# Kernel optimization log

Measured on AMD Instinct MI355X. Metric: run time of the kernel, lower is better.

Reference implementation:

```python
"""Hybrid decoder trunk: DEPTH layers, each a single pre-norm mixer sub-layer whose mixing width is split into
parallel head groups (Hymba-style): HGRN2 gated linear recurrence (state expansion), S5 complex-diagonal
state-space layer, and differential attention with partial rotary. Each branch carries a Mamba-style SiLU
gate path. One combined input projection, one output projection, residual add, final RMSNorm.

Inputs: x (BATCH, SEQ, D_MODEL) float32 plus per-layer parameters stacked on a leading DEPTH axis.
Output: (BATCH, SEQ, D_MODEL).
"""
import math
import jax, jax.numpy as jnp
from jax import lax
import numpy as np

D_MODEL = 1024
BATCH = 2
SEQ = 8192
DEPTH = 2

D_MIX = D_MODEL
HGRN_WIDTH = D_MIX // 4
HGRN_HEAD_DIM = 64
HGRN_HEADS = HGRN_WIDTH // HGRN_HEAD_DIM
HGRN_CHUNK = 16
LB_FLOOR = 1e-30
S5_WIDTH = D_MIX // 4
S5_GROUP = 16
S5_GROUPS = S5_WIDTH // S5_GROUP
S5_STATE = 64
S5_DT_MIN = 1e-3
S5_DT_MAX = 1e-1
ATTN_WIDTH = D_MIX - HGRN_WIDTH - S5_WIDTH
DIFF_HEAD_DIM = 64
DIFF_V_DIM = 2 * DIFF_HEAD_DIM
DIFF_HEADS = ATTN_WIDTH // DIFF_V_DIM
ROPE_DIM = DIFF_HEAD_DIM // 4
ROPE_THETA = 500000.0
Q_BLOCK = 128
MASK_VALUE = -1e30
EPS = 1e-6
D_IN = 4 * HGRN_WIDTH + 2 * S5_WIDTH + 4 * ATTN_WIDTH


def _in_splits():
    sizes = [HGRN_WIDTH] * 4 + [S5_WIDTH] * 2 + [ATTN_WIDTH] * 4
    return [int(v) for v in np.cumsum(sizes)[:-1]]


def rmsnorm(x, w):
    xf = x.astype(jnp.float32)
    return xf * lax.rsqrt(jnp.mean(xf * xf, axis=-1, keepdims=True) + EPS) * w.astype(jnp.float32)


def hgrn2_mixer(q, f_raw, v, lb, g_norm_w):
    """q, f_raw, v: (B,S,HGRN_WIDTH); lb: (HGRN_WIDTH,) lower bound. Returns (B,S,HGRN_WIDTH)."""
    b, s, _ = q.shape
    n = s // HGRN_CHUNK
    q = jax.nn.silu(q)
    log_f = jnp.logaddexp(jnp.log(jnp.maximum(lb, LB_FLOOR)), jnp.log1p(-lb) + jax.nn.log_sigmoid(f_raw))
    k = -jnp.expm1(log_f)

    def to_chunks(t):
        return t.reshape(b, n, HGRN_CHUNK, HGRN_HEADS, HGRN_HEAD_DIM).transpose(0, 3, 1, 2, 4)

    qc, kc, vc, lfc = to_chunks(q), to_chunks(k), to_chunks(v), to_chunks(log_f)
    cum = jnp.cumsum(lfc, axis=3)
    causal = jnp.tril(jnp.ones((HGRN_CHUNK, HGRN_CHUNK), dtype=bool))[:, :, None]
    rel = cum[..., :, None, :] - cum[..., None, :, :]
    decay = jnp.where(causal, jnp.exp(jnp.where(causal, rel, 0.0)), 0.0)
    scores = jnp.einsum('bhntd,bhnsd,bhntsd->bhnts', qc, kc, decay)
    o_intra = jnp.einsum('bhnts,bhnsv->bhntv', scores, vc)
    last = cum[..., -1:, :]
    chunk_upd = jnp.einsum('bhnsd,bhnsv->bhndv', kc * jnp.exp(last - cum), vc)
    chunk_decay = jnp.exp(last[..., 0, :])

    def step(state, inp):
        dec, upd = inp
        return dec[..., None] * state + upd, state

    init = jnp.zeros((b, HGRN_HEADS, HGRN_HEAD_DIM, HGRN_HEAD_DIM), jnp.float32)
    _, prev = lax.scan(step, init, (jnp.moveaxis(chunk_decay, 2, 0), jnp.moveaxis(chunk_upd, 2, 0)))
    prev = jnp.moveaxis(prev, 0, 2)
    o_inter = jnp.einsum('bhntd,bhndv->bhntv', qc * jnp.exp(cum), prev)
    o = (o_intra + o_inter).transpose(0, 2, 3, 1, 4).reshape(b, s, HGRN_HEADS, HGRN_HEAD_DIM)
    o = rmsnorm(o, g_norm_w)
    return o.reshape(b, s, HGRN_WIDTH)


def s5_mixer(u, a_re, a_im, b_re, b_im, c_re, c_im, log_dt, d_skip, glu_w, glu_b):
    """u: (B,S,S5_WIDTH). Complex-diagonal SSM per group of 16 channels, ZOH discretisation."""
    bsz, s, _ = u.shape
    ug = u.reshape(bsz, s, S5_GROUPS, S5_GROUP)
    dt = jnp.exp(log_dt)[:, None]
    mag = jnp.exp(dt * a_re)
    ab_re = mag * jnp.cos(dt * a_im)
    ab_im = mag * jnp.sin(dt * a_im)
    den = a_re * a_re + a_im * a_im
    num_re = ab_re - 1.0
    num_im = ab_im
    z_re = (num_re * a_re + num_im * a_im) / den
    z_im = (num_im * a_re - num_re * a_im) / den
    bb_re = z_re[..., None] * b_re - z_im[..., None] * b_im
    bb_im = z_re[..., None] * b_im + z_im[..., None] * b_re
    bu_re = jnp.einsum('gpc,bsgc->bsgp', bb_re, ug)
    bu_im = jnp.einsum('gpc,bsgc->bsgp', bb_im, ug)
    at_re = jnp.broadcast_to(ab_re, bu_re.shape)
    at_im = jnp.broadcast_to(ab_im, bu_im.shape)

    def combine(left, right):
        a1r, a1i, b1r, b1i = left
        a2r, a2i, b2r, b2i = right
        return (a1r * a2r - a1i * a2i,
                a1r * a2i + a1i * a2r,
                a2r * b1r - a2i * b1i + b2r,
                a2r * b1i + a2i * b1r + b2i)

    _, _, x_re, x_im = lax.associative_scan(combine, (at_re, at_im, bu_re, bu_im), axis=1)
    y = jnp.einsum('gcp,bsgp->bsgc', c_re, x_re) - jnp.einsum('gcp,bsgp->bsgc', c_im, x_im)
    y = y.reshape(bsz, s, S5_WIDTH) + d_skip * u
    y = jax.nn.gelu(y)
    return y * jax.nn.sigmoid(y @ glu_w + glu_b)


def partial_rope(t, cos, sin):
    """t: (..., S, DIFF_HEAD_DIM); rotate the first ROPE_DIM dims."""
    half = ROPE_DIM // 2
    r1 = t[..., :half]
    r2 = t[..., half:ROPE_DIM]
    rot = jnp.concatenate([r1 * cos - r2 * sin, r2 * cos + r1 * sin], axis=-1)
    return jnp.concatenate([rot, t[..., ROPE_DIM:]], axis=-1)


def diff_attention(q, k, v, lam, lambda_init, subln_w):
    """q,k,v: (B,S,ATTN_WIDTH). Causal differential attention. Returns (B,S,ATTN_WIDTH)."""
    b, s, _ = q.shape
    pos = jnp.arange(s, dtype=jnp.float32)
    inv_freq = ROPE_THETA ** (-jnp.arange(0, ROPE_DIM, 2, dtype=jnp.float32) / ROPE_DIM)
    ang = pos[:, None] * inv_freq[None, :]
    cos, sin = jnp.cos(ang), jnp.sin(ang)
    q = q.reshape(b, s, DIFF_HEADS, 2, DIFF_HEAD_DIM).transpose(0, 2, 3, 1, 4)
    k = k.reshape(b, s, DIFF_HEADS, 2, DIFF_HEAD_DIM).transpose(0, 2, 3, 1, 4)
    v = v.reshape(b, s, DIFF_HEADS, DIFF_V_DIM).transpose(0, 2, 1, 3)
    q = partial_rope(q, cos, sin) * (DIFF_HEAD_DIM ** -0.5)
    k = partial_rope(k, cos, sin)
    outs = []
    for blk in range(s // Q_BLOCK):
        q0 = blk * Q_BLOCK
        kv_len = q0 + Q_BLOCK
        qb = q[:, :, :, q0:kv_len]
        sc = jnp.einsum('bhmqd,bhmkd->bhmqk', qb, k[:, :, :, :kv_len])
        mask = (q0 + jnp.arange(Q_BLOCK))[:, None] >= jnp.arange(kv_len)[None, :]
        p = jax.nn.softmax(jnp.where(mask, sc, MASK_VALUE), axis=-1)
        w = p[:, :, 0] - lam * p[:, :, 1]
        outs.append(jnp.einsum('bhqk,bhkv->bhqv', w, v[:, :, :kv_len]))
    o = jnp.concatenate(outs, axis=2)
    o = rmsnorm(o, subln_w) * (1.0 - lambda_init)
    return o.transpose(0, 2, 1, 3).reshape(b, s, ATTN_WIDTH)


def setup_inputs(seed: int = 0) -> dict:
    key = jax.random.key(seed)
    ks = jax.random.split(key, 22)
    nrm = jax.random.normal
    f32 = jnp.float32
    return {
        "x": nrm(ks[0], (BATCH, SEQ, D_MODEL), f32),
        "norm_w": 1.0 + 0.02 * nrm(ks[1], (DEPTH, D_MODEL), f32),
        "w_in": nrm(ks[2], (DEPTH, D_MODEL, D_IN), f32) * D_MODEL ** -0.5,
        "w_out": nrm(ks[3], (DEPTH, D_MIX, D_MODEL), f32) * D_MIX ** -0.5,
        "hgrn_lb_logits": nrm(ks[4], (DEPTH, HGRN_WIDTH), f32),
        "hgrn_norm_w": 1.0 + 0.02 * nrm(ks[5], (DEPTH, HGRN_HEAD_DIM), f32),
        "s5_a_re": -0.5 + 0.01 * nrm(ks[6], (DEPTH, S5_GROUPS, S5_STATE), f32),
        "s5_a_im": math.pi * jnp.arange(S5_STATE, dtype=f32) + 0.01 * nrm(ks[7], (DEPTH, S5_GROUPS, S5_STATE), f32),
        "s5_b_re": nrm(ks[8], (DEPTH, S5_GROUPS, S5_STATE, S5_GROUP), f32) * (2 * S5_GROUP) ** -0.5,
        "s5_b_im": nrm(ks[9], (DEPTH, S5_GROUPS, S5_STATE, S5_GROUP), f32) * (2 * S5_GROUP) ** -0.5,
        "s5_c_re": nrm(ks[10], (DEPTH, S5_GROUPS, S5_GROUP, S5_STATE), f32) * S5_STATE ** -0.5,
        "s5_c_im": nrm(ks[11], (DEPTH, S5_GROUPS, S5_GROUP, S5_STATE), f32) * S5_STATE ** -0.5,
        "s5_log_dt": jax.random.uniform(ks[12], (DEPTH, S5_GROUPS), f32, math.log(S5_DT_MIN), math.log(S5_DT_MAX)),
        "s5_d": nrm(ks[13], (DEPTH, S5_WIDTH), f32),
        "s5_glu_w": nrm(ks[14], (DEPTH, S5_WIDTH, S5_WIDTH), f32) * S5_WIDTH ** -0.5,
        "s5_glu_b": 0.01 * nrm(ks[15], (DEPTH, S5_WIDTH), f32),
        "diff_lq1": 0.1 * nrm(ks[16], (DEPTH, DIFF_HEAD_DIM), f32),
        "diff_lk1": 0.1 * nrm(ks[17], (DEPTH, DIFF_HEAD_DIM), f32),
        "diff_lq2": 0.1 * nrm(ks[18], (DEPTH, DIFF_HEAD_DIM), f32),
        "diff_lk2": 0.1 * nrm(ks[19], (DEPTH, DIFF_HEAD_DIM), f32),
        "diff_subln_w": 1.0 + 0.02 * nrm(ks[20], (DEPTH, DIFF_V_DIM), f32),
        "final_norm_w": 1.0 + 0.02 * nrm(ks[21], (D_MODEL,), f32),
    }


def reference(x, norm_w, w_in, w_out, hgrn_lb_logits, hgrn_norm_w, s5_a_re, s5_a_im, s5_b_re, s5_b_im,
              s5_c_re, s5_c_im, s5_log_dt, s5_d, s5_glu_w, s5_glu_b, diff_lq1, diff_lk1, diff_lq2, diff_lk2,
              diff_subln_w, final_norm_w):
    f32 = jnp.float32
    in_dtype = x.dtype
    h_res = x.astype(f32)
    lb_p = jax.nn.softmax(hgrn_lb_logits.astype(f32), axis=0)
    lb_all = jnp.cumsum(lb_p, axis=0) - lb_p[0:1]
    splits = _in_splits()
    for l in range(DEPTH):
        h = rmsnorm(h_res, norm_w[l])
        proj = h @ w_in[l].astype(f32)
        hq, hf, hi, hg, su, sg, aq, ak, av, ag = jnp.split(proj, splits, axis=-1)
        o_h = hgrn2_mixer(hq, hf, hi, lb_all[l], hgrn_norm_w[l]) * jax.nn.silu(hg)
        o_s = s5_mixer(su, s5_a_re[l].astype(f32), s5_a_im[l].astype(f32), s5_b_re[l].astype(f32),
                       s5_b_im[l].astype(f32), s5_c_re[l].astype(f32), s5_c_im[l].astype(f32),
                       s5_log_dt[l].astype(f32), s5_d[l].astype(f32), s5_glu_w[l].astype(f32),
                       s5_glu_b[l].astype(f32)) * jax.nn.silu(sg)
        lambda_init = 0.8 - 0.6 * math.exp(-0.3 * l)
        lam = (jnp.exp(jnp.sum(diff_lq1[l].astype(f32) * diff_lk1[l].astype(f32)))
               - jnp.exp(jnp.sum(diff_lq2[l].astype(f32) * diff_lk2[l].astype(f32))) + lambda_init)
        o_a = diff_attention(aq, ak, av, lam, lambda_init, diff_subln_w[l]) * jax.nn.silu(ag)
        mix = jnp.concatenate([o_h, o_s, o_a], axis=-1)
        h_res = h_res + mix @ w_out[l].astype(f32)
    return rmsnorm(h_res, final_norm_w).astype(in_dtype)
```

## Files before the change

kernel.hip:

```cpp
#include <hip/hip_runtime.h>
#include <hip/hip_cooperative_groups.h>
#include <cstdio>
#include <cstdint>
namespace pg8 {
#define PG8_LAS __attribute__((address_space(3)))
typedef unsigned short bf16_t;
typedef short bf16x8 __attribute__((ext_vector_type(8)));
typedef float f32x4 __attribute__((ext_vector_type(4)));
typedef unsigned u32x4 __attribute__((ext_vector_type(4)));
constexpr int BM = 256, BK = 64, HALF = 128, HTB = HALF * BK * 2  , STAGE_BYTES = 8 * HTB, NXCD = 8, WGM = 8;

__host__ __device__ __forceinline__ int lds_byte(int r, int c) { const int st = (r >> 4) * 2 + (c >> 5), rr = r & 15, cc = c & 31, ob = rr * 64 + cc * 2; return st * 1024 + (ob ^ (((ob >> 9) & 1) << 5)); }
__host__ __device__ __forceinline__ void stage_rc(int b, int& R, int& C) { const int st = b / 1024, sb = b % 1024, swz = sb ^ (((sb >> 9) & 1) << 5); R = (st >> 1) * 16 + swz / 64; C = (st & 1) * 32 + (swz % 64) / 2; }
__host__ __device__ __forceinline__ int perm32(int rho) { const int n = rho >> 4, i = rho & 15; return 8 * (i >> 2) + 4 * n + (i & 3); }

struct Unit { int pm, pn; };
struct Gemm { const bf16_t* A; const bf16_t* Bt; int M, N, K; };

struct StaticOrder {
    int nM, nN, nwg, G, c;
    __host__ __device__ void init(int M, int N, int G_, int c_) { nM = M / BM; nN = N / BM; nwg = nM * nN; G = G_; c = c_; }
    __host__ __device__ bool next(int i, Unit& u) const {
        const long L = (long)i * G + c; if (L >= nwg) return false;
        int wgid = (int)L; { const int q = nwg / NXCD, r = nwg % NXCD, xcd = wgid % NXCD, off = wgid / NXCD; wgid = (xcd < r ? xcd * (q + 1) : r * (q + 1) + (xcd - r) * q) + off; }
// ... 22 lines not shown
    __device__ __forceinline__ void operator()(const f32x4 (&acc)[2][2][4][2], const Unit& u, int wr, int wc, int fr, int fq) const {
        const int row0 = u.pm * BM + wr * 64 + fr; int colt = u.pn * BM; bf16_t* base = O;
        float sc = 1.f; if (split_cols) { const int t = colt / split_cols; base += (size_t)t * split_stride; colt -= t * split_cols; if (t == 0) sc = scale0; }
        const int col0 = colt + wc * 32 + 8 * fq, bcol0 = u.pn * BM + wc * 32 + 8 * fq;
        f32x4 bv[2][2];
#pragma unroll
        for (int bj = 0; bj < 2; ++bj)
#pragma unroll
            for (int n = 0; n < 2; ++n) bv[bj][n] = bias ? *(const f32x4*)(bias + bcol0 + bj * HALF + 4 * n) : (f32x4){0.f, 0.f, 0.f, 0.f};
#pragma unroll
        for (int ai = 0; ai < 2; ++ai)
#pragma unroll
            for (int m = 0; m < 4; ++m) { bf16_t* rowp = base + (size_t)(row0 + ai * HALF + m * 16) * ldc + col0;
#pragma unroll
                for (int bj = 0; bj < 2; ++bj) { f32x4 v0 = acc[ai][bj][m][0] + bv[bj][0], v1 = acc[ai][bj][m][1] + bv[bj][1];
                    if (ACT == 1) { f32x2 a = gelu_pk((f32x2){v0[0], v0[1]}), b = gelu_pk((f32x2){v0[2], v0[3]}), c = gelu_pk((f32x2){v1[0], v1[1]}), d = gelu_pk((f32x2){v1[2], v1[3]});
                        v0 = (f32x4){a.x, a.y, b.x, b.y}; v1 = (f32x4){c.x, c.y, d.x, d.y}; }
                    v0 = v0 * sc; v1 = v1 * sc; u32x4 w; w.x = cvt_pk_bf16(v0[0], v0[1]); w.y = cvt_pk_bf16(v0[2], v0[3]); w.z = cvt_pk_bf16(v1[0], v1[1]); w.w = cvt_pk_bf16(v1[2], v1[3]);
                    *(u32x4*)(rowp + bj * HALF) = w; } }
    }
};
__device__ __forceinline__ float bf2f(unsigned short h) { return __uint_as_float(((unsigned)h) << 16); }
#define WT_RSRC(base, bytes) __builtin_amdgcn_make_buffer_rsrc((void*)(base), 0, (int)(bytes), 0x00020000)
#define WT_ST16(rsrc, byteoff, v) __builtin_amdgcn_raw_buffer_store_b128((v), (rsrc), (unsigned)(byteoff), 0, 16)
__device__ __forceinline__ float sigm(float v) { return __builtin_amdgcn_rcpf(1.0f + __builtin_amdgcn_exp2f(-1.4426950408889634f * v)); }
struct EpiInProj {
    static constexpr bool PERM = true, AFTER_DRAIN = false;
    bf16_t* O; const float* rope; float qscale; const float* rowss; unsigned* sucnt;
    __device__ __forceinline__ void operator()(const f32x4 (&acc)[2][2][4][2], const Unit& u, int wr, int wc, int fr, int fq) const {
        const int row0 = u.pm * BM + wr * 64 + fr, col0 = u.pn * BM + wc * 32 + 8 * fq;
        const bool ropewave = (u.pn >= 6 && u.pn < 10) && ((wc & 1) == 0);
        const float sc = (u.pn == 6 || u.pn == 7) ? qscale : 1.f;
        const float sgn = (fq == 0) ? -1.f : 1.f;
        const bool pub = (u.pn == 4) || (u.pn == 1) || (u.pn == 2);
        const __amdgpu_buffer_rsrc_t orsrc = WT_RSRC(O, 16384u * 3584u * 2u);
#pragma unroll
        for (int ai = 0; ai < 2; ++ai)
#pragma unroll
            for (int m = 0; m < 4; ++m) {
                const int row = row0 + ai * HALF + m * 16;
                bf16_t* rowp = O + (size_t)row * 3584 + col0;
                const float scr = rowss ? sc * __builtin_amdgcn_rsqf(rowss[row] * (1.0f / 1024.0f) + 1e-6f) : sc;
                f32x4 cs[4];
                if (ropewave) { const float* rp = rope + (size_t)(row & 8191) * 16;
#pragma unroll
                    for (int k = 0; k < 4; ++k) cs[k] = *(const f32x4*)(rp + 4 * k); }
#pragma unroll
                for (int bj = 0; bj < 2; ++bj) {
                    f32x4 v0 = acc[ai][bj][m][0], v1 = acc[ai][bj][m][1];
                    if (ropewave) {
                        float v[8] = {v0[0], v0[1], v0[2], v0[3], v1[0], v1[1], v1[2], v1[3]};
#pragma unroll
                        for (int j = 0; j < 8; ++j) {
                            const float p = __shfl_xor(v[j], 16);
                            const float c = cs[j >> 1][(j & 1) * 2], s = cs[j >> 1][(j & 1) * 2 + 1];
                            const float nv = v[j] * c + sgn * p * s;
                            v[j] = (fq < 2) ? nv : v[j];
                        }
                        v0 = (f32x4){v[0], v[1], v[2], v[3]}; v1 = (f32x4){v[4], v[5], v[6], v[7]};
                    }
                    v0 = v0 * scr; v1 = v1 * scr;
                    u32x4 w; w.x = cvt_pk_bf16(v0[0], v0[1]); w.y = cvt_pk_bf16(v0[2], v0[3]); w.z = cvt_pk_bf16(v1[0], v1[1]); w.w = cvt_pk_bf16(v1[2], v1[3]);
                    if (pub) WT_ST16(orsrc, ((size_t)row * 3584 + col0 + bj * HALF) * 2, w); else *(u32x4*)(rowp + bj * HALF) = w;
                }
                asm volatile("" ::: "memory");
            }
        if (pub) { asm volatile("s_waitcnt vmcnt(0)" ::: "memory"); if (fr == 0 && fq == 0) (void)__hip_atomic_fetch_add(sucnt + (u.pn == 4 ? 0 : 16), 1u, __ATOMIC_RELAXED, __HIP_MEMORY_SCOPE_AGENT); }
    }
};
template <bool NEXT> struct EpiRes {
    static constexpr bool PERM = false, AFTER_DRAIN = false;
    const float* base; float* out; float* rowss; const float* nw; bf16_t* XN;
    __device__ __forceinline__ void operator()(const f32x4 (&acc)[2][2][4][2], const Unit& u, int wr, int wc, int fr, int fq) const {
        typedef unsigned u32x2 __attribute__((ext_vector_type(2)));
        const int col0 = u.pn * BM + wc * 32 + 4 * fq;
        f32x4 wv[2][2];
        if (NEXT) {
#pragma unroll
            for (int bj = 0; bj < 2; ++bj)
#pragma unroll
                for (int n = 0; n < 2; ++n) wv[bj][n] = *(const f32x4*)(nw + col0 + bj * HALF + n * 16);
        }
#pragma unroll
        for (int ai = 0; ai < 2; ++ai)
#pragma unroll
            for (int m = 0; m < 4; ++m) {
                const int row = u.pm * BM + ai * HALF + wr * 64 + m * 16 + fr;
                const size_t off = (size_t)row * 1024 + col0;
                float ss = 0.f;
#pragma unroll
                for (int bj = 0; bj < 2; ++bj)
#pragma unroll
                    for (int n = 0; n < 2; ++n) { const f32x4 bs = *(const f32x4*)(base + off + bj * HALF + n * 16); const f32x4 o = bs + acc[ai][bj][m][n]; *(f32x4*)(out + off + bj * HALF + n * 16) = o;
                        if (NEXT) { ss += (o[0] * o[0] + o[1] * o[1]) + (o[2] * o[2] + o[3] * o[3]); const f32x4 x = o * wv[bj][n];
                            u32x2 w; w.x = cvt_pk_bf16(x[0], x[1]); w.y = cvt_pk_bf16(x[2], x[3]); *(u32x2*)(XN + off + bj * HALF + n * 16) = w; } }
                if (NEXT) { ss += __shfl_xor(ss, 16); ss += __shfl_xor(ss, 32); if (fq == 0) atomicAdd(rowss + row, ss); }
                if (m & 1) asm volatile("" ::: "memory");
            }
    }
};
struct EpiResFinal {
    static constexpr bool PERM = false, AFTER_DRAIN = true;
    const float* base; float* out; float* rowss2; unsigned* cnt; const float* fw;
    __device__ __forceinline__ void operator()(const f32x4 (&)[2][2][4][2], const Unit&, int, int, int, int) const {}
    __device__ __forceinline__ void fused(f32x4 (&acc)[2][2][4][2], const Unit& u, int wr, int wc, int fr, int fq, PG8_LAS unsigned char*, int wid, int lane) const {
        const int col0 = u.pn * BM + wc * 32 + 4 * fq;
#pragma unroll
        for (int ai = 0; ai < 2; ++ai)
#pragma unroll
            for (int m = 0; m < 4; ++m) {
                const int row = u.pm * BM + ai * HALF + wr * 64 + m * 16 + fr;
                const size_t off = (size_t)row * 1024 + col0;
                float ss = 0.f;
#pragma unroll
                for (int bj = 0; bj < 2; ++bj)
#pragma unroll
                    for (int n = 0; n < 2; ++n) { const f32x4 o = *(const f32x4*)(base + off + bj * HALF + n * 16) + acc[ai][bj][m][n]; acc[ai][bj][m][n] = o;
                        ss += (o[0] * o[0] + o[1] * o[1]) + (o[2] * o[2] + o[3] * o[3]); }
                ss += __shfl_xor(ss, 16); ss += __shfl_xor(ss, 32);
                if (fq == 0) (void)__hip_atomic_fetch_add(rowss2 + row, ss, __ATOMIC_RELAXED, __HIP_MEMORY_SCOPE_AGENT);
                if (m & 1) asm volatile("" ::: "memory");
            }
        asm volatile("s_waitcnt vmcnt(0)" ::: "memory");
        __builtin_amdgcn_s_barrier(); asm volatile("" ::: "memory");
        if (wid == 0) {
            if (lane == 0) (void)__hip_atomic_fetch_add(cnt + u.pm, 1u, __ATOMIC_RELAXED, __HIP_MEMORY_SCOPE_AGENT);
            unsigned spins = 0;
            while ((unsigned)__builtin_amdgcn_readfirstlane(__hip_atomic_load(cnt + u.pm, __ATOMIC_RELAXED, __HIP_MEMORY_SCOPE_AGENT)) < 4u) { __builtin_amdgcn_s_sleep(4); if (++spins > (1u << 20)) break; }
            __builtin_amdgcn_fence(__ATOMIC_ACQUIRE, "agent");
            asm volatile("s_waitcnt vmcnt(0)" ::: "memory");
        }
        __builtin_amdgcn_s_barrier(); asm volatile("" ::: "memory");
        f32x4 wv[2][2];
#pragma unroll
        for (int bj = 0; bj < 2; ++bj)
#pragma unroll
            for (int n = 0; n < 2; ++n) wv[bj][n] = *(const f32x4*)(fw + col0 + bj * HALF + n * 16);
#pragma unroll
        for (int ai = 0; ai < 2; ++ai)
#pragma unroll
            for (int m = 0; m < 4; ++m) {
                const int row = u.pm * BM + ai * HALF + wr * 64 + m * 16 + fr;
                const size_t off = (size_t)row * 1024 + col0;
                const float rs = __builtin_amdgcn_rsqf(__hip_atomic_load(rowss2 + row, __ATOMIC_RELAXED, __HIP_MEMORY_SCOPE_AGENT) * (1.0f / 1024.0f) + 1e-6f);
#pragma unroll
                for (int bj = 0; bj < 2; ++bj)
#pragma unroll
                    for (int n = 0; n < 2; ++n) *(f32x4*)(out + off + bj * HALF + n * 16) = acc[ai][bj][m][n] * rs * wv[bj][n];
            }
    }
// ... 397 lines not shown
  __device__ __forceinline__ bool next(int i,AttnUnit&u)const{ if(i>=2)return false; const int s=vcu&15; u.bh=vcu>>4; u.qb=(i==0)?31-s:s; return true; }
  __device__ __forceinline__ void a_ready(const AttnUnit&)const{}
  __device__ __forceinline__ void done(const AttnUnit&)const{}
};
template<class Sched,int THRL=8> __device__ __forceinline__ void attn_phase(char*lds,const AttnTensors&T,const Sched&S){
  AttnUnit u;
  for(int i=0;S.next(i,u);++i){ S.a_ready(u); attn_unit<THRL>(u.bh>>3,u.bh&7,u.qb,T.Q,T.K,T.V,T.O,lds); S.done(u); }
}
#undef SBAR
#undef WAIT_BAR
}
namespace cg = cooperative_groups;
constexpr int NWAVES = 8;
constexpr int BATCH = 2, T = 8192, D = 1024, DIN = 3584, M = BATCH * T, DEPTH = 2;
constexpr float EPS = 1e-6f;
constexpr size_t MiB = 1u << 20;
constexpr size_t WS_CTL = 0;
constexpr size_t WS_TAB = 64 * 1024;
constexpr size_t WS_ROWSS = 128 * 1024;
constexpr size_t WS_ROWSS2 = 192 * 1024;
constexpr size_t WS_PCNT = 14336;
constexpr size_t WS_SUCNT = 15616;
constexpr size_t WS_SCNT = 14592;
constexpr size_t WS_WIN = 2 * MiB;
constexpr size_t WS_WOUT = 16 * MiB;
constexpr size_t WS_GLU = 20 * MiB;
constexpr size_t WS_ROPE = 20 * MiB + 512 * 1024;
constexpr size_t WS_S5A = 21 * MiB;
constexpr size_t WS_S5B = 21 * MiB + 64 * 1024;
constexpr size_t WS_S5C = 21 * MiB + 256 * 1024;
constexpr size_t WS_HU = 22 * MiB;
constexpr size_t WS_HA = 30 * MiB;
constexpr size_t WS_XLOC = 31 * MiB;
constexpr size_t WS_XN = 34 * MiB;
constexpr size_t WS_O = WS_XN;
constexpr size_t WS_PROJ = 66 * MiB;
constexpr size_t WS_MIX = 178 * MiB;
constexpr size_t WS_YG = 210 * MiB;
constexpr size_t WS_YGS = 218 * MiB;
constexpr size_t WS_END = 226 * MiB;
constexpr int LDS_BYTES = 147456, RING_BYTES = 131072;

#define GAS __attribute__((address_space(1)))
#define LAS __attribute__((address_space(3)))
typedef unsigned short bf16;
typedef unsigned v4u __attribute__((ext_vector_type(4)));
typedef unsigned v2u __attribute__((ext_vector_type(2)));
typedef float f32x4 __attribute__((ext_vector_type(4)));
typedef short bf16x8 __attribute__((ext_vector_type(8)));
#define LDS_WAIT() asm volatile("s_waitcnt lgkmcnt(0)" ::: "memory")
__device__ __forceinline__ unsigned f2bf(float f) { unsigned u = __builtin_bit_cast(unsigned, f); return (u + 0x7fffu + ((u >> 16) & 1u)) >> 16; }
__device__ __forceinline__ unsigned pk2(float lo, float hi) { return f2bf(lo) | (f2bf(hi) << 16); }
__device__ __forceinline__ float bflo(unsigned w) { return __uint_as_float(w << 16); }
__device__ __forceinline__ float bfhi(unsigned w) { return __uint_as_float(w & 0xffff0000u); }
__device__ __forceinline__ float bf1(bf16 h) { return __uint_as_float(((unsigned)h) << 16); }
__device__ __forceinline__ float sigmf(float v) { return __builtin_amdgcn_rcpf(1.0f + __builtin_amdgcn_exp2f(-1.4426950408889634f * v)); }
__device__ __forceinline__ float siluf(float v) { return v * sigmf(v); }
__device__ __forceinline__ float wave_sum(float v) {
#pragma unroll
    for (int o = 1; o < 64; o <<= 1) v += __shfl_xor(v, o);
    return v;
}
__device__ __forceinline__ void p0_transpose_item(const float* W, int K, int N, bf16* WT, LAS float* scr, int item, int lane) {
    const int nblk = N / 32, kb = item / nblk, nb = item % nblk, k0 = 64 * kb, n0 = 32 * nb;
#pragma unroll 8
    for (int i = 0; i < 32; ++i) { const int kk = 2 * i + (lane >> 5); scr[kk * 33 + (lane & 31)] = W[(size_t)(k0 + kk) * N + n0 + (lane & 31)]; }
    LDS_WAIT(); asm volatile("" ::: "memory");
    const int c = lane & 7;
#pragma unroll
    for (int j = 0; j < 4; ++j) { const int n = (lane >> 3) + 8 * j; const LAS float* s = scr + (8 * c) * 33 + n;
        v4u o; o.x = pk2(s[0 * 33], s[1 * 33]); o.y = pk2(s[2 * 33], s[3 * 33]); o.z = pk2(s[4 * 33], s[5 * 33]); o.w = pk2(s[6 * 33], s[7 * 33]);
        *(v4u*)(WT + (size_t)(n0 + n) * K + k0 + 8 * c) = o; }
    LDS_WAIT(); asm volatile("" ::: "memory");
}
template <bool OUTF> __device__ __forceinline__ void rms_row(const float* xrow, const float* w, bf16* orow, float* frow, int lane) {
    const f32x4* xr = (const f32x4*)xrow + lane; const f32x4* wr = (const f32x4*)w + lane;
    f32x4 v[4]; float s = 0.f;
#pragma unroll
    for (int j = 0; j < 4; ++j) { v[j] = xr[64 * j]; s += (v[j].x * v[j].x + v[j].y * v[j].y) + (v[j].z * v[j].z + v[j].w * v[j].w); }
    const float rs = 1.0f / sqrtf(wave_sum(s) * (1.f / D) + EPS);
#pragma unroll
    for (int j = 0; j < 4; ++j) { const f32x4 ww = wr[64 * j]; const f32x4 o = v[j] * rs * ww;
        if (OUTF) ((f32x4*)frow + lane)[64 * j] = o;
        else ((v2u*)orow + lane)[64 * j] = (v2u){pk2(o.x, o.y), pk2(o.z, o.w)}; }
}

typedef GAS unsigned gu32;
#define RLX_AGENT __ATOMIC_RELAXED, __HIP_MEMORY_SCOPE_AGENT
#define XB_TMO      128
#define XB_XCNT(j)  (256  + 64 * (j))
#define XB_XSUB(j)  (1280 + 64 * (j))
#define XB_XGEN(j)  (2304 + 64 * (j))
#define XB_TOP      3328
#define XB_TOPGEN   3392
#define XCD_BAR_WORDS 3456
#define XB_SPIN_CAP (1u << 18)

__device__ __forceinline__ unsigned xb_ld(unsigned* p)              { return __hip_atomic_load(p, __ATOMIC_RELAXED, __HIP_MEMORY_SCOPE_AGENT); }
__device__ __forceinline__ unsigned xb_add(unsigned* p, unsigned v) { return __hip_atomic_fetch_add(p, v, __ATOMIC_RELAXED, __HIP_MEMORY_SCOPE_AGENT); }
// ... 62 lines not shown
        const int e = ec >> 4, c = ec & 15;
        const int l = e >> 10, g = (e >> 6) & 15, p = e & 63;
        const double dt = (double)expf(in[12][l * 16 + g]);
        const double are = (double)in[6][e], aim = (double)in[7][e];
        const double mag = (double)expf((float)(dt * are));
        double tt = dt * aim * (1.0 / TWO_PI); tt -= __builtin_floor(tt);
        const float ang = (float)(tt * TWO_PI);
        const double abr = mag * (double)cosf(ang), abi = mag * (double)sinf(ang);
        const double den = are * are + aim * aim, nr = abr - 1.0, ni = abi;
        const double zr = (nr * are + ni * aim) / den, zi = (ni * are - nr * aim) / den;
        if (c == 0) {
            double pr = abr, pi = abi;
#pragma unroll
            for (int q = 0; q < 7; ++q) { const double r2 = pr * pr - pi * pi, i2 = 2.0 * pr * pi; pr = r2; pi = i2; }
            float* sa = (float*)(ws + WS_S5A) + (size_t)(l * 16 + g) * 256;
            sa[p] = (float)abr; sa[64 + p] = (float)abi; sa[128 + p] = (float)pr; sa[192 + p] = (float)pi;
        }
        bf16* bm = (bf16*)(ws + WS_S5B) + (size_t)(l * 16 + g) * 2048;
        const double br = in[8][(size_t)e * 16 + c], bi = in[9][(size_t)e * 16 + c];
        bm[p * 16 + c] = (bf16)f2bf((float)(zr * br - zi * bi)); bm[(64 + p) * 16 + c] = (bf16)f2bf((float)(zr * bi + zi * br));
        bf16* cm = (bf16*)(ws + WS_S5C) + (size_t)(l * 16 + g) * 2048;
        cm[c * 128 + p] = (bf16)f2bf(in[10][(size_t)(l * 16 + g) * 1024 + c * 64 + p]); cm[c * 128 + 64 + p] = (bf16)f2bf(-in[11][(size_t)(l * 16 + g) * 1024 + c * 64 + p]);
    }
}
__device__ __forceinline__ void prologue(const Args& a, LAS unsigned char* lds, int vcu, int G, int wave, int lane) {
    const bool defer_s5 = false;
    unsigned char* ws = a.ws;
    LAS float* scr = (LAS float*)(lds + wave * 16384);
    const int gw = vcu * NWAVES + wave, NGW = G * NWAVES;
    constexpr int I_IN = (D / 64) * (DIN / 32), I_OUT = (D / 64) * (D / 32), I_GLU = (256 / 64) * (256 / 32);
    constexpr int NITEMS = DEPTH * (I_IN + I_OUT + I_GLU);
    for (int it = gw; it < NITEMS; it += NGW) {
        int r = it; const int l = r / (I_IN + I_OUT + I_GLU); r -= l * (I_IN + I_OUT + I_GLU);
        if (r < I_IN) { p0_transpose_item(a.in[2] + (size_t)l * D * DIN, D, DIN, (bf16*)(ws + WS_WIN) + (size_t)l * DIN * D, scr, r, lane); continue; } r -= I_IN;
        if (r < I_OUT) { p0_transpose_item(a.in[3] + (size_t)l * D * D, D, D, (bf16*)(ws + WS_WOUT) + (size_t)l * D * D, scr, r, lane); continue; } r -= I_OUT;
        p0_transpose_item(a.in[14] + (size_t)l * 65536, 256, 256, (bf16*)(ws + WS_GLU) + (size_t)l * 65536, scr, r, lane);
    }
    for (int m = gw; m < M; m += 2 * NGW) {
        const int m2 = m + NGW; const bool has2 = m2 < M;
        const f32x4* x1 = (const f32x4*)(a.in[0] + (size_t)m * D) + lane; const f32x4* x2 = (const f32x4*)(a.in[0] + (size_t)(has2 ? m2 : m) * D) + lane; const f32x4* wr = (const f32x4*)a.in[1] + lane;
        f32x4 v1[4], v2[4]; float s1 = 0.f, s2 = 0.f;
#pragma unroll
        for (int j = 0; j < 4; ++j) { v1[j] = x1[64 * j]; v2[j] = x2[64 * j]; }
#pragma unroll
        for (int j = 0; j < 4; ++j) { s1 += (v1[j].x * v1[j].x + v1[j].y * v1[j].y) + (v1[j].z * v1[j].z + v1[j].w * v1[j].w); s2 += (v2[j].x * v2[j].x + v2[j].y * v2[j].y) + (v2[j].z * v2[j].z + v2[j].w * v2[j].w); }
        const float r1 = 1.0f / sqrtf(wave_sum(s1) * (1.f / D) + EPS), r2 = 1.0f / sqrtf(wave_sum(s2) * (1.f / D) + EPS);
#pragma unroll
        for (int j = 0; j < 4; ++j) { const f32x4 ww = wr[64 * j]; const f32x4 o1 = v1[j] * r1 * ww, o2 = v2[j] * r2 * ww;
            ((v2u*)((bf16*)(ws + WS_XN) + (size_t)m * D) + lane)[64 * j] = (v2u){pk2(o1.x, o1.y), pk2(o1.z, o1.w)};
            if (has2) ((v2u*)((bf16*)(ws + WS_XN) + (size_t)m2 * D) + lane)[64 * j] = (v2u){pk2(o2.x, o2.y), pk2(o2.z, o2.w)}; }
        if (lane == 0) { ((float*)(ws + WS_ROWSS))[m] = 0.f; ((float*)(ws + WS_ROWSS2))[m] = 0.f; if (has2) { ((float*)(ws + WS_ROWSS))[m2] = 0.f; ((float*)(ws + WS_ROWSS2))[m2] = 0.f; } }
    }
    const int gt = gw * 64 + lane, NGT = NGW * 64;
    const double TWO_PI = 6.283185307179586476925;
    for (int e = gt; e < 8192 * 8; e += NGT) {
        const int pos = e >> 3, i = e & 7;
        const double invf[8] = {1.0, 0.19392274474868576, 0.03760603093086393, 0.007292664737217109, 0.001414213562373095, 0.0002742481756762073, 5.318295896944988e-05, 1.031338537721246e-05};
        double inv = invf[0];
#pragma unroll
        for (int q = 1; q < 8; ++q) inv = (i == q) ? invf[q] : inv;
        double tt = (double)pos * inv * (1.0 / TWO_PI); tt -= __builtin_floor(tt);
        const float ang = (float)(tt * TWO_PI);
        float* rp = (float*)(ws + WS_ROPE) + (size_t)e * 2; rp[0] = cosf(ang); rp[1] = sinf(ang);
    }
    if (!defer_s5) s5_prep(a.in, ws, gt, NGT);
}

// ... 577 lines not shown
    const int lo = args.ph_lo, hi = args.ph_hi;
    volatile LAS unsigned* MISC = (volatile LAS unsigned*)(lds + LDS_BYTES - 256);
    if (tid < 32) MISC[tid] = 0u;
    __syncthreads();
    unsigned* barw = (unsigned*)(ws + WS_CTL);
    XcdBarrier bar; bar.bar = barw; bar.x = 0; bar.st = MISC + 8;
    int ph = 0;
#ifndef MK_DIS
#define MK_DIS 0
#endif
#define EN(bit) (!((MK_DIS >> (bit)) & 1))
#ifndef MK_REP
#define MK_REP 0
#endif
#define REPS(bit) for (int rep_ = 0; rep_ < 1 + ((MK_REP >> (bit)) & 1); ++rep_)
#define IN(k) (lo <= (k) && (k) < hi)
#define SEAM() do { if (IN(ph) && IN(ph + 1)) { xcd_barrier(bar); if ((MK_REP >> 10) & 1) xcd_barrier(bar); } ++ph; RELAUNDER(); } while (0)
    bf16* PROJ = (bf16*)(ws + WS_PROJ); bf16* XN = (bf16*)(ws + WS_XN); bf16* MIX = (bf16*)(ws + WS_MIX);
    const int NGW = G * NWAVES;
#define gw (vcu * NWAVES + wave)

    const float** tabw = (const float**)(ws + WS_TAB);
    bar = xcd_barrier_post(barw, MISC + 8);
    if (IN(ph) && EN(0)) { if (bx == 0) {
            if (tid == 0) {
#pragma unroll
                for (int i = 0; i < 22; ++i) tabw[i] = args.in[i]; } }
        REPS(0) { __syncthreads(); prologue(args, lds, vcu, G, wave, lane); } }
    const PA pa{(const float* const*)tabw, args.out, ws};
    if (lo < 0) grid.sync();
    SEAM();
    for (int layer = 0; layer < DEPTH; ++layer) {
        if (IN(ph) && EN(1)) REPS(1) {
            pg8::Gemm g{XN, (const bf16*)(ws + WS_WIN) + (size_t)layer * DIN * D, M, DIN, D}; pg8::StaticOrder S; S.init(M, DIN, G, bx);
            pg8::EpiInProj E{PROJ, (const float*)(ws + WS_ROPE), attn_body::C2, layer == 0 ? nullptr : (const float*)(ws + WS_ROWSS), (unsigned*)(ws + WS_SUCNT) + layer * 64};
            pg8::gemm_phase<pg8::EpiInProj, pg8::StaticOrder, PG8_ALIGN, PG8_SP2>(lds, g, S, E);
            if (G == 256 && bx >= 128) {
                __syncthreads();
                if (wave == 0) { unsigned* sucnt = (unsigned*)(ws + WS_SUCNT) + layer * 64; unsigned spins = 0;
                    while ((unsigned)__builtin_amdgcn_readfirstlane(__hip_atomic_load(sucnt, __ATOMIC_RELAXED, __HIP_MEMORY_SCOPE_AGENT)) < 512u) { __builtin_amdgcn_s_sleep(4); if (++spins > (1u << 22)) break; }
                    __builtin_amdgcn_fence(__ATOMIC_ACQUIRE, "agent"); asm volatile("s_waitcnt vmcnt(0)" ::: "memory"); }
                __syncthreads();
                RELAUNDER();
                for (int it = (bx - 128) * NWAVES + wave; it < 2048; it += 128 * NWAVES) s5_item<false>(pa, lds, layer, it, wave, lane);
            }
        }
        if (G == 256) { ++ph; RELAUNDER(); } else SEAM();
        if (IN(ph)) {
            if (G == 256) {
                __syncthreads();
                if (wave == 0) { unsigned* hcnt = (unsigned*)(ws + WS_SUCNT) + layer * 64 + 16; unsigned spins = 0;
                    while ((unsigned)__builtin_amdgcn_readfirstlane(__hip_atomic_load(hcnt, __ATOMIC_RELAXED, __HIP_MEMORY_SCOPE_AGENT)) < 1024u) { __builtin_amdgcn_s_sleep(4); if (++spins > (1u << 22)) break; }
                    __builtin_amdgcn_fence(__ATOMIC_ACQUIRE, "agent"); asm volatile("s_waitcnt vmcnt(0)" ::: "memory"); }
                __syncthreads();
            }
            if (EN(2) && G != 256) REPS(2) for (int it = gw; it < 2048; it += NGW) s5_item<false>(pa, lds, layer, it, wave, lane);
            RELAUNDER();
            if (EN(3)) REPS(3) for (int v = vcu; v < 256; v += G) hgrn_pair<false>(pa, lds, layer, v >> 5, v & 31, wave, lane);
            xcd_barrier(bar);
            unsigned* scnt = (unsigned*)(ws + WS_SCNT) + layer * 64;
            { unsigned ndone = 0;
              if (wave < 2) { for (int t2 = wave * G + vcu; t2 < 512; t2 += 2 * G) { hgrn_scan(pa, t2, lane); ++ndone; } }
              else if (wave == 2) { for (int t2 = vcu; t2 < 32; t2 += G) { s5_scan(pa, layer, t2, lane); ++ndone; } }
              if (ndone) { asm volatile("s_waitcnt vmcnt(0)" ::: "memory"); if (lane == 0) (void)__hip_atomic_fetch_add(scnt, ndone, __ATOMIC_RELAXED, __HIP_MEMORY_SCOPE_AGENT); } }
            __syncthreads();
            const attn_body::AttnTensors AT{(const attn_body::bf16*)PROJ, (const attn_body::bf16*)PROJ, (const attn_body::bf16*)PROJ, (attn_body::bf16*)(ws + WS_O)};
            if (EN(4)) REPS(4) for (int v = vcu; v < 256; v += G) { const attn_body::StaticOrder S(v); attn_body::attn_phase<attn_body::StaticOrder>((char*)lds_raw, AT, S); }
        }
        ++ph; RELAUNDER();
        if (IN(ph)) {
            __syncthreads();
            if (wave == 0) { unsigned* scnt = (unsigned*)(ws + WS_SCNT) + layer * 64; unsigned spins = 0;
                while ((unsigned)__builtin_amdgcn_readfirstlane(__hip_atomic_load(scnt, __ATOMIC_RELAXED, __HIP_MEMORY_SCOPE_AGENT)) < 544u) { __builtin_amdgcn_s_sleep(4); if (++spins > (1u << 22)) break; }
                __builtin_amdgcn_fence(__ATOMIC_ACQUIRE, "agent"); asm volatile("s_waitcnt vmcnt(0)" ::: "memory"); }
            __syncthreads();
            if (EN(5)) REPS(5) for (int it = gw; it < 2048; it += NGW) s5_item<true>(pa, lds, layer, it, wave, lane);
            RELAUNDER();
            if (EN(6)) REPS(6) for (int v = vcu; v < 256; v += G) { const int bh = v >> 5, s = v & 31; const HRaw r1 = hgrn_load<true>(pa, bh, s, wave, lane), r2 = hgrn_load<true>(pa, bh, 63 - s, wave, lane); hgrn_item2<true>(pa, lds, layer, bh, s, wave, lane, r1); hgrn_item2<true>(pa, lds, layer, bh, 63 - s, wave, lane, r2); }
        }
        SEAM();
        const int cb0 = (G > 64) ? 64 : 0;
        if (IN(ph) && bx >= cb0) {
            const float l1 = wave_sum(pa.in[16][layer * 64 + lane] * pa.in[17][layer * 64 + lane]), l2 = wave_sum(pa.in[18][layer * 64 + lane] * pa.in[19][layer * 64 + lane]);
            const float linit = (layer == 0) ? 0.2f : 0.35550906759096934f;
            const float lam = __expf(l1) - __expf(l2) + linit;
            if (EN(7)) REPS(7) { const int nw_ = (G - cb0) * NWAVES; int m = (bx - cb0) * NWAVES + wave;
                for (; m + 3 * nw_ < M; m += 4 * nw_) combine_rows<4>(pa, layer, lam, 1.f - linit, (size_t)m, (size_t)nw_, lane);
                for (; m < M; m += nw_) combine_rows<1>(pa, layer, lam, 1.f - linit, (size_t)m, 0, lane); }
        }
        if (IN(ph) && EN(8) && (bx < 64 || G <= 64)) REPS(8) {
            __syncthreads();
            int kglu = 256; asm volatile("" : "+s"(kglu));
            pg8::Gemm g{(const bf16*)(ws + WS_YG), (const bf16*)(ws + WS_GLU) + (size_t)layer * 65536, M, 256, kglu}; pg8::StaticOrder S; S.init(M, 256, G, bx);
            pg8::EpiGlu E{(const bf16*)(ws + WS_YGS), pa.in[15] + layer * 256, MIX};
            pg8::gemm_phase<pg8::EpiGlu, pg8::StaticOrder, PG8_ALIGN, PG8_SP2>(lds, g, S, E);
        }
        SEAM();
        if (IN(ph) && EN(9)) for (int rep_ = 0; rep_ < 1 + (((MK_REP >> 9) & 1) && layer == 0); ++rep_) {
            pg8::Gemm g{MIX, (const bf16*)(ws + WS_WOUT) + (size_t)layer * D * D, M, D, D}; pg8::StaticOrder S; S.init(M, D, G, bx);
            if (layer + 1 < DEPTH) { pg8::EpiRes<true> E{layer == 0 ? pa.in[0] : pa.out, pa.out, (float*)(ws + WS_ROWSS), pa.in[1] + (layer + 1) * D, XN};
                pg8::gemm_phase<pg8::EpiRes<true>, pg8::StaticOrder, PG8_ALIGN, PG8_SP2>(lds, g, S, E); }
            else if (G == 256) { pg8::EpiResFinal E{layer == 0 ? pa.in[0] : pa.out, pa.out, (float*)(ws + WS_ROWSS2), (unsigned*)(ws + WS_PCNT), pa.in[21]};
                pg8::gemm_phase<pg8::EpiResFinal, pg8::StaticOrder, false, PG8_SP2>(lds, g, S, E); }
            else { pg8::EpiRes<false> E{layer == 0 ? pa.in[0] : pa.out, pa.out, nullptr, nullptr, nullptr};
                pg8::gemm_phase<pg8::EpiRes<false>, pg8::StaticOrder, PG8_ALIGN, PG8_SP2>(lds, g, S, E); }
        }
        if (layer + 1 < DEPTH) { SEAM(); continue; }
        if (G == 256) break;
        SEAM();
        if (IN(ph)) {
            for (int m = gw; m < M; m += NGW) rms_row<true>(pa.out + (size_t)m * D, pa.in[21], nullptr, pa.out + (size_t)m * D, lane);
        }
    }
#undef IN
#undef SEAM
}
constexpr int N_PHASES = 1 + DEPTH * 5 + 1;

#ifndef MK_SPLIT
#define MK_SPLIT 0
#endif
extern "C" void kernel_launch(void* const* d_in, const int* in_sizes, int n_in, void* d_out, int out_size, void* d_ws, size_t ws_size, hipStream_t stream) {
    static int grid = 0;
    if (grid == 0) {
        if (n_in != 22 || in_sizes[0] != M * D || out_size != M * D || ws_size < WS_END) { fprintf(stderr, "kernel_launch: unexpected shapes (n_in %d, in0 %d, out %d, ws %zu)\n", n_in, n_in > 0 ? in_sizes[0] : -1, out_size, ws_size); grid = -1; return; }
        int dev = 0, cus = 0, per_cu = 0;
        hipGetDevice(&dev); hipDeviceGetAttribute(&cus, hipDeviceAttributeMultiprocessorCount, dev);
        hipFuncSetAttribute((const void*)hymba_fwd, hipFuncAttributeMaxDynamicSharedMemorySize, LDS_BYTES);
        hipOccupancyMaxActiveBlocksPerMultiprocessor(&per_cu, (const void*)hymba_fwd, NWAVES * 64, LDS_BYTES);
        (void)hipGetLastError();
        if (per_cu < 1) per_cu = 1;
        grid = cus * per_cu; if (grid > 256) grid = 256;
        fprintf(stderr, "kernel_launch: cus %d per_cu %d grid %d\n", cus, per_cu, grid);
    }
    if (grid < 0) return;
    Args a{};
    for (int i = 0; i < 22; ++i) a.in[i] = (const float*)d_in[i];
// ... 12 lines not shown
```

Baseline: 1.058 ms.

## Store inter-layer residual as bf16 and fold next-layer norm weight into W_in

The layer-0 residual output is now written only once, as a bf16 buffer that serves both as the next in-projection's A operand and as the final residual base. Previously it went to an fp32 output plus a separate normalized bf16 copy. The layer-1 RMSNorm weight is folded into the transposed in-projection weights at prep time, so the epilogue no longer multiplies by it. The early publish/spin-wait for the HGRN columns is dropped in favour of a plain grid seam. This cuts residual write and read traffic, but the fp32 residual path is now rounded to bf16, which costs accuracy, and the removed fine-grained overlap may add a full barrier.

```diff
diff --git a/kernel.hip b/kernel.hip
--- a/kernel.hip
+++ b/kernel.hip
@@ -78,7 +78,7 @@
         const bool ropewave = (u.pn >= 6 && u.pn < 10) && ((wc & 1) == 0);
         const float sc = (u.pn == 6 || u.pn == 7) ? qscale : 1.f;
         const float sgn = (fq == 0) ? -1.f : 1.f;
-        const bool pub = (u.pn == 4) || (u.pn == 1) || (u.pn == 2);
+        const bool pub = (u.pn == 4);
         const __amdgpu_buffer_rsrc_t orsrc = WT_RSRC(O, 16384u * 3584u * 2u);
 #pragma unroll
         for (int ai = 0; ai < 2; ++ai)
@@ -111,22 +111,15 @@
                 }
                 asm volatile("" ::: "memory");
             }
-        if (pub) { asm volatile("s_waitcnt vmcnt(0)" ::: "memory"); if (fr == 0 && fq == 0) (void)__hip_atomic_fetch_add(sucnt + (u.pn == 4 ? 0 : 16), 1u, __ATOMIC_RELAXED, __HIP_MEMORY_SCOPE_AGENT); }
+        if (pub) { asm volatile("s_waitcnt vmcnt(0)" ::: "memory"); if (fr == 0 && fq == 0) (void)__hip_atomic_fetch_add(sucnt, 1u, __ATOMIC_RELAXED, __HIP_MEMORY_SCOPE_AGENT); }
     }
 };
 template <bool NEXT> struct EpiRes {
     static constexpr bool PERM = false, AFTER_DRAIN = false;
-    const float* base; float* out; float* rowss; const float* nw; bf16_t* XN;
+    const float* base; float* out; float* rowss; const bf16_t* baseh; bf16_t* XN;
     __device__ __forceinline__ void operator()(const f32x4 (&acc)[2][2][4][2], const Unit& u, int wr, int wc, int fr, int fq) const {
         typedef unsigned u32x2 __attribute__((ext_vector_type(2)));
         const int col0 = u.pn * BM + wc * 32 + 4 * fq;
-        f32x4 wv[2][2];
-        if (NEXT) {
-#pragma unroll
-            for (int bj = 0; bj < 2; ++bj)
-#pragma unroll
-                for (int n = 0; n < 2; ++n) wv[bj][n] = *(const f32x4*)(nw + col0 + bj * HALF + n * 16);
-        }
 #pragma unroll
         for (int ai = 0; ai < 2; ++ai)
 #pragma unroll
@@ -137,9 +130,15 @@
 #pragma unroll
                 for (int bj = 0; bj < 2; ++bj)
 #pragma unroll
-                    for (int n = 0; n < 2; ++n) { const f32x4 bs = *(const f32x4*)(base + off + bj * HALF + n * 16); const f32x4 o = bs + acc[ai][bj][m][n]; *(f32x4*)(out + off + bj * HALF + n * 16) = o;
-                        if (NEXT) { ss += (o[0] * o[0] + o[1] * o[1]) + (o[2] * o[2] + o[3] * o[3]); const f32x4 x = o * wv[bj][n];
-                            u32x2 w; w.x = cvt_pk_bf16(x[0], x[1]); w.y = cvt_pk_bf16(x[2], x[3]); *(u32x2*)(XN + off + bj * HALF + n * 16) = w; } }
+                    for (int n = 0; n < 2; ++n) {
+                        f32x4 bs;
+                        if (NEXT) bs = *(const f32x4*)(base + off + bj * HALF + n * 16);
+                        else { const u32x2 hb = *(const u32x2*)(baseh + off + bj * HALF + n * 16); bs = (f32x4){__uint_as_float(hb.x << 16), __uint_as_float(hb.x & 0xffff0000u), __uint_as_float(hb.y << 16), __uint_as_float(hb.y & 0xffff0000u)}; }
+                        const f32x4 o = bs + acc[ai][bj][m][n];
+                        if (NEXT) { ss += (o[0] * o[0] + o[1] * o[1]) + (o[2] * o[2] + o[3] * o[3]);
+                            u32x2 w; w.x = cvt_pk_bf16(o[0], o[1]); w.y = cvt_pk_bf16(o[2], o[3]); *(u32x2*)(XN + off + bj * HALF + n * 16) = w; }
+                        else *(f32x4*)(out + off + bj * HALF + n * 16) = o;
+                    }
                 if (NEXT) { ss += __shfl_xor(ss, 16); ss += __shfl_xor(ss, 32); if (fq == 0) atomicAdd(rowss + row, ss); }
                 if (m & 1) asm volatile("" ::: "memory");
             }
@@ -147,9 +146,10 @@
 };
 struct EpiResFinal {
     static constexpr bool PERM = false, AFTER_DRAIN = true;
-    const float* base; float* out; float* rowss2; unsigned* cnt; const float* fw;
+    const bf16_t* baseh; float* out; float* rowss2; unsigned* cnt; const float* fw;
     __device__ __forceinline__ void operator()(const f32x4 (&)[2][2][4][2], const Unit&, int, int, int, int) const {}
     __device__ __forceinline__ void fused(f32x4 (&acc)[2][2][4][2], const Unit& u, int wr, int wc, int fr, int fq, PG8_LAS unsigned char*, int wid, int lane) const {
+        typedef unsigned u32x2 __attribute__((ext_vector_type(2)));
         const int col0 = u.pn * BM + wc * 32 + 4 * fq;
 #pragma unroll
         for (int ai = 0; ai < 2; ++ai)
@@ -161,7 +161,8 @@
 #pragma unroll
                 for (int bj = 0; bj < 2; ++bj)
 #pragma unroll
-                    for (int n = 0; n < 2; ++n) { const f32x4 o = *(const f32x4*)(base + off + bj * HALF + n * 16) + acc[ai][bj][m][n]; acc[ai][bj][m][n] = o;
+                    for (int n = 0; n < 2; ++n) { const u32x2 hb = *(const u32x2*)(baseh + off + bj * HALF + n * 16);
+                        const f32x4 o = (f32x4){__uint_as_float(hb.x << 16), __uint_as_float(hb.x & 0xffff0000u), __uint_as_float(hb.y << 16), __uint_as_float(hb.y & 0xffff0000u)} + acc[ai][bj][m][n]; acc[ai][bj][m][n] = o;
                         ss += (o[0] * o[0] + o[1] * o[1]) + (o[2] * o[2] + o[3] * o[3]); }
                 ss += __shfl_xor(ss, 16); ss += __shfl_xor(ss, 32);
                 if (fq == 0) (void)__hip_atomic_fetch_add(rowss2 + row, ss, __ATOMIC_RELAXED, __HIP_MEMORY_SCOPE_AGENT);
@@ -625,13 +626,14 @@
 constexpr size_t WS_HU = 22 * MiB;
 constexpr size_t WS_HA = 30 * MiB;
 constexpr size_t WS_XLOC = 31 * MiB;
-constexpr size_t WS_XN = 34 * MiB;
+constexpr size_t WS_XN = 32 * MiB;
 constexpr size_t WS_O = WS_XN;
-constexpr size_t WS_PROJ = 66 * MiB;
-constexpr size_t WS_MIX = 178 * MiB;
-constexpr size_t WS_YG = 210 * MiB;
-constexpr size_t WS_YGS = 218 * MiB;
-constexpr size_t WS_END = 226 * MiB;
+constexpr size_t WS_PROJ = 64 * MiB;
+constexpr size_t WS_MIX = 176 * MiB;
+constexpr size_t WS_YG = 208 * MiB;
+constexpr size_t WS_YGS = 216 * MiB;
+constexpr size_t WS_HRES = 224 * MiB;
+constexpr size_t WS_END = 256 * MiB;
 constexpr int LDS_BYTES = 147456, RING_BYTES = 131072;
 
 #define GAS __attribute__((address_space(1)))
@@ -654,10 +656,10 @@
     for (int o = 1; o < 64; o <<= 1) v += __shfl_xor(v, o);
     return v;
 }
-__device__ __forceinline__ void p0_transpose_item(const float* W, int K, int N, bf16* WT, LAS float* scr, int item, int lane) {
+__device__ __forceinline__ void p0_transpose_item(const float* W, int K, int N, bf16* WT, LAS float* scr, int item, int lane, const float* kscale = nullptr) {
     const int nblk = N / 32, kb = item / nblk, nb = item % nblk, k0 = 64 * kb, n0 = 32 * nb;
 #pragma unroll 8
-    for (int i = 0; i < 32; ++i) { const int kk = 2 * i + (lane >> 5); scr[kk * 33 + (lane & 31)] = W[(size_t)(k0 + kk) * N + n0 + (lane & 31)]; }
+    for (int i = 0; i < 32; ++i) { const int kk = 2 * i + (lane >> 5); scr[kk * 33 + (lane & 31)] = W[(size_t)(k0 + kk) * N + n0 + (lane & 31)] * (kscale ? kscale[k0 + kk] : 1.0f); }
     LDS_WAIT(); asm volatile("" ::: "memory");
     const int c = lane & 7;
 #pragma unroll
@@ -786,7 +788,7 @@
     constexpr int NITEMS = DEPTH * (I_IN + I_OUT + I_GLU);
     for (int it = gw; it < NITEMS; it += NGW) {
         int r = it; const int l = r / (I_IN + I_OUT + I_GLU); r -= l * (I_IN + I_OUT + I_GLU);
-        if (r < I_IN) { p0_transpose_item(a.in[2] + (size_t)l * D * DIN, D, DIN, (bf16*)(ws + WS_WIN) + (size_t)l * DIN * D, scr, r, lane); continue; } r -= I_IN;
+        if (r < I_IN) { p0_transpose_item(a.in[2] + (size_t)l * D * DIN, D, DIN, (bf16*)(ws + WS_WIN) + (size_t)l * DIN * D, scr, r, lane, l > 0 ? a.in[1] + (size_t)l * D : nullptr); continue; } r -= I_IN;
         if (r < I_OUT) { p0_transpose_item(a.in[3] + (size_t)l * D * D, D, D, (bf16*)(ws + WS_WOUT) + (size_t)l * D * D, scr, r, lane); continue; } r -= I_OUT;
         p0_transpose_item(a.in[14] + (size_t)l * 65536, 256, 256, (bf16*)(ws + WS_GLU) + (size_t)l * 65536, scr, r, lane);
     }
@@ -1430,7 +1432,7 @@
     SEAM();
     for (int layer = 0; layer < DEPTH; ++layer) {
         if (IN(ph) && EN(1)) REPS(1) {
-            pg8::Gemm g{XN, (const bf16*)(ws + WS_WIN) + (size_t)layer * DIN * D, M, DIN, D}; pg8::StaticOrder S; S.init(M, DIN, G, bx);
+            pg8::Gemm g{layer == 0 ? (const bf16*)XN : (const bf16*)(ws + WS_HRES), (const bf16*)(ws + WS_WIN) + (size_t)layer * DIN * D, M, DIN, D}; pg8::StaticOrder S; S.init(M, DIN, G, bx);
             pg8::EpiInProj E{PROJ, (const float*)(ws + WS_ROPE), attn_body::C2, layer == 0 ? nullptr : (const float*)(ws + WS_ROWSS), (unsigned*)(ws + WS_SUCNT) + layer * 64};
             pg8::gemm_phase<pg8::EpiInProj, pg8::StaticOrder, PG8_ALIGN, PG8_SP2>(lds, g, S, E);
             if (G == 256 && bx >= 128) {
@@ -1443,15 +1445,8 @@
                 for (int it = (bx - 128) * NWAVES + wave; it < 2048; it += 128 * NWAVES) s5_item<false>(pa, lds, layer, it, wave, lane);
             }
         }
-        if (G == 256) { ++ph; RELAUNDER(); } else SEAM();
+        SEAM();
         if (IN(ph)) {
-            if (G == 256) {
-                __syncthreads();
-                if (wave == 0) { unsigned* hcnt = (unsigned*)(ws + WS_SUCNT) + layer * 64 + 16; unsigned spins = 0;
-                    while ((unsigned)__builtin_amdgcn_readfirstlane(__hip_atomic_load(hcnt, __ATOMIC_RELAXED, __HIP_MEMORY_SCOPE_AGENT)) < 1024u) { __builtin_amdgcn_s_sleep(4); if (++spins > (1u << 22)) break; }
-                    __builtin_amdgcn_fence(__ATOMIC_ACQUIRE, "agent"); asm volatile("s_waitcnt vmcnt(0)" ::: "memory"); }
-                __syncthreads();
-            }
             if (EN(2) && G != 256) REPS(2) for (int it = gw; it < 2048; it += NGW) s5_item<false>(pa, lds, layer, it, wave, lane);
             RELAUNDER();
             if (EN(3)) REPS(3) for (int v = vcu; v < 256; v += G) hgrn_pair<false>(pa, lds, layer, v >> 5, v & 31, wave, lane);
@@ -1496,11 +1491,11 @@
         SEAM();
         if (IN(ph) && EN(9)) for (int rep_ = 0; rep_ < 1 + (((MK_REP >> 9) & 1) && layer == 0); ++rep_) {
             pg8::Gemm g{MIX, (const bf16*)(ws + WS_WOUT) + (size_t)layer * D * D, M, D, D}; pg8::StaticOrder S; S.init(M, D, G, bx);
-            if (layer + 1 < DEPTH) { pg8::EpiRes<true> E{layer == 0 ? pa.in[0] : pa.out, pa.out, (float*)(ws + WS_ROWSS), pa.in[1] + (layer + 1) * D, XN};
+            if (layer + 1 < DEPTH) { pg8::EpiRes<true> E{pa.in[0], nullptr, (float*)(ws + WS_ROWSS), nullptr, (bf16*)(ws + WS_HRES)};
                 pg8::gemm_phase<pg8::EpiRes<true>, pg8::StaticOrder, PG8_ALIGN, PG8_SP2>(lds, g, S, E); }
-            else if (G == 256) { pg8::EpiResFinal E{layer == 0 ? pa.in[0] : pa.out, pa.out, (float*)(ws + WS_ROWSS2), (unsigned*)(ws + WS_PCNT), pa.in[21]};
+            else if (G == 256) { pg8::EpiResFinal E{(const bf16*)(ws + WS_HRES), pa.out, (float*)(ws + WS_ROWSS2), (unsigned*)(ws + WS_PCNT), pa.in[21]};
                 pg8::gemm_phase<pg8::EpiResFinal, pg8::StaticOrder, false, PG8_SP2>(lds, g, S, E); }
-            else { pg8::EpiRes<false> E{layer == 0 ? pa.in[0] : pa.out, pa.out, nullptr, nullptr, nullptr};
+            else { pg8::EpiRes<false> E{nullptr, pa.out, nullptr, (const bf16*)(ws + WS_HRES), nullptr};
                 pg8::gemm_phase<pg8::EpiRes<false>, pg8::StaticOrder, PG8_ALIGN, PG8_SP2>(lds, g, S, E); }
         }
         if (layer + 1 < DEPTH) { SEAM(); continue; }
```

Measured after the change: 1.049 ms. Within noise of the previous version (-0.9%).
